# Kernel tuning notes

Hardware: AMD Instinct MI355X
Metric: run time of the kernel (lower is better)

## Reference

```python
import jax, jax.numpy as jnp
from jax import lax
import numpy as np

D_MODEL = 1024
BATCH = 16
SEQ = 256
DEPTH = 4
DEC_BATCH = 2
DEC_SEQ = 1024
PAST_LEN = 512

GRID_W = 64
HEAD_DIM = 64
H_RWKV = 4
H_NA = 4
H_GQA = 8
H_GQA_KV = 2
GQA_GROUP = H_GQA // H_GQA_KV
W_RWKV = H_RWKV * HEAD_DIM
W_NA = H_NA * HEAD_DIM
W_GQA = H_GQA * HEAD_DIM
W_GQA_KV = H_GQA_KV * HEAD_DIM
LORA_W = 64
LORA_A = 64
LORA_G = 128
SHORT_CONV = 3
RWKV_IN = 3 * W_RWKV + 2 * LORA_W + 2 * LORA_A + LORA_G
NA_IN = 3 * W_NA
GQA_IN = W_GQA + 2 * W_GQA_KV
D_IN = RWKV_IN + NA_IN + GQA_IN
NA_ROWS = 8
NA_COLS = 16
Q_BLOCK = 128
ROPE_BASE = 10000.0
ROPE_FREQ = HEAD_DIM // 4
D_FF = ((8 * D_MODEL + 3 * 256 - 1) // (3 * 256)) * 256
DEEPNORM_ALPHA = (2 * DEPTH) ** 0.25
DEEPNORM_BETA = (8 * DEPTH) ** -0.25
LN_EPS = 1e-5
RMS_EPS = 1e-6
GN_EPS = 64e-5
NEG_INF = -1e30


def _layer_norm(x, w, b):
    xf = x.astype(jnp.float32)
    mu = jnp.mean(xf, -1, keepdims=True)
    var = jnp.mean(jnp.square(xf - mu), -1, keepdims=True)
    return ((xf - mu) * lax.rsqrt(var + LN_EPS) * w + b).astype(x.dtype)


def _rms_norm(x, w):
    xf = x.astype(jnp.float32)
    return (xf * lax.rsqrt(jnp.mean(xf * xf, -1, keepdims=True) + RMS_EPS) * w).astype(x.dtype)


def _axial_rope(x):
    t = jnp.arange(x.shape[1])
    inv = ROPE_BASE ** (-jnp.arange(ROPE_FREQ, dtype=jnp.float32) / ROPE_FREQ)

    def rotate(xa, pos):
        ang = pos.astype(jnp.float32)[:, None] * inv
        cos, sin = jnp.cos(ang)[None, :, None, :], jnp.sin(ang)[None, :, None, :]
        x1 = xa[..., :ROPE_FREQ].astype(jnp.float32)
        x2 = xa[..., ROPE_FREQ:].astype(jnp.float32)
        return jnp.concatenate([x1 * cos - x2 * sin, x2 * cos + x1 * sin], -1)

    half = HEAD_DIM // 2
    out = jnp.concatenate([rotate(x[..., :half], t // GRID_W), rotate(x[..., half:], t % GRID_W)], -1)
    return out.astype(x.dtype)


def _blocked_attention(q, k, v):
    b, lq, hk, g, d = q.shape
    qb = jnp.moveaxis(q.reshape(b, lq // Q_BLOCK, Q_BLOCK, hk, g, d), 1, 0)

    def block(qi):
        s = jnp.einsum('bqhgd,bkhd->bhgqk', qi, k).astype(jnp.float32) * d ** -0.5
        p = jax.nn.softmax(s, axis=-1).astype(v.dtype)
        return jnp.einsum('bhgqk,bkhd->bqhgd', p, v)

    o = lax.map(block, qb)
    return jnp.moveaxis(o, 0, 1).reshape(b, lq, hk * g * d)


def _neighbourhood_attention(q, k, v, k_ctx, v_ctx, rpb):
    b, s, h, d = q.shape
    rows = s // GRID_W
    kh = min(NA_ROWS, rows)
    qg = q.reshape(b, rows, GRID_W, h, d)
    kg = k.reshape(b, rows, GRID_W, h, d)
    vg = v.reshape(b, rows, GRID_W, h, d)
    r = jnp.arange(rows)
    row_idx = jnp.clip(r - kh // 2, 0, rows - kh)[:, None] + jnp.arange(kh)[None, :]
    kb = jnp.take(kg, row_idx, axis=1)
    vb = jnp.take(vg, row_idx, axis=1)
    col = jnp.arange(GRID_W)
    c0 = jnp.clip(col - NA_COLS // 2, 0, GRID_W - NA_COLS)
    in_win = (col[None, :] >= c0[:, None]) & (col[None, :] < c0[:, None] + NA_COLS)
    dr = row_idx - r[:, None] + NA_ROWS - 1
    dc = jnp.clip(col[None, :] - col[:, None], 1 - NA_COLS, NA_COLS - 1) + NA_COLS - 1
    bias = rpb[:, dr[:, None, :, None], dc[None, :, None, :]].astype(jnp.float32)
    scale = d ** -0.5
    s_nb = jnp.einsum('brqhd,brjchd->bhrqjc', qg, kb).astype(jnp.float32) * scale + bias
    s_nb = jnp.where(in_win[:, None, :], s_nb, NEG_INF)
    s_ctx = jnp.einsum('brqhd,bkhd->bhrqk', qg, k_ctx).astype(jnp.float32) * scale
    n_nb = kh * GRID_W
    p = jax.nn.softmax(jnp.concatenate([s_nb.reshape(b, h, rows, GRID_W, n_nb), s_ctx], -1), axis=-1)
    p = p.astype(v.dtype)
    o = (jnp.einsum('bhrqjc,brjchd->brqhd', p[..., :n_nb].reshape(b, h, rows, GRID_W, kh, GRID_W), vb)
         + jnp.einsum('bhrqk,bkhd->brqhd', p[..., n_nb:], v_ctx))
    return o.reshape(b, s, h * d)


def _short_conv(x, w):
    n = x.shape[1]
    xp = jnp.pad(x, ((0, 0), (SHORT_CONV // 2, SHORT_CONV // 2), (0, 0)))
    return sum(xp[:, j:j + n] * w[j] for j in range(SHORT_CONV))


def _wkv_scan(s0, r, w, kk, a, k, v, reverse):
    def step(s, inp):
        r_t, w_t, kk_t, a_t, k_t, v_t = inp
        sk = jnp.einsum('bhvk,bhk->bhv', s, kk_t)
        s = (s * w_t[:, :, None, :] - sk[..., None] * (a_t * kk_t)[:, :, None, :]
             + v_t[..., None] * k_t[:, :, None, :])
        return s, jnp.einsum('bhvk,bhk->bhv', s, r_t)

    xs = tuple(jnp.moveaxis(t, 1, 0) for t in (r, w, kk, a, k, v))
    s_fin, o = lax.scan(step, s0, xs, reverse=reverse)
    return s_fin, jnp.moveaxis(o, 0, 1)


def _rwkv_mix(feat, s0_f, s0_b, p):
    conv, w0, w2, a0, a2, g2, k_k, k_a, r_k, lnx_w, lnx_b = p
    b, n, _ = feat.shape
    f = _short_conv(feat, conv).astype(jnp.float32)
    o1, o2, o3 = W_RWKV, 2 * W_RWKV, 3 * W_RWKV
    o4 = o3 + 2 * LORA_W
    o5 = o4 + 2 * LORA_A
    r, k, v = f[..., :o1], f[..., o1:o2], f[..., o2:o3]
    wd = f[..., o3:o4].reshape(b, n, 2, LORA_W)
    ad = f[..., o4:o5].reshape(b, n, 2, LORA_A)
    gd = f[..., o5:]
    log_w = -jax.nn.softplus(-(w0 + jnp.einsum('bndr,drc->bndc', jnp.tanh(wd), w2))) - 0.5
    decay = jnp.exp(-jnp.exp(log_w))
    a = jax.nn.sigmoid(a0 + jnp.einsum('bndr,drc->bndc', ad, a2))
    g = jax.nn.sigmoid(gd) @ g2
    heads = lambda t: t.reshape(t.shape[:-1] + (H_RWKV, HEAD_DIM))
    kk = heads(k * k_k)
    kk = kk / jnp.maximum(jnp.sqrt(jnp.sum(kk * kk, -1, keepdims=True)), 1e-12)
    k_dir = heads(k[:, :, None, :] * (1 + (a - 1) * k_a))
    decay, a = heads(decay), heads(a)
    r_h, v_h = heads(r), heads(v)
    s_f, o_f = _wkv_scan(s0_f.astype(jnp.float32), r_h, decay[:, :, 0], kk, a[:, :, 0], k_dir[:, :, 0], v_h, False)
    s_b, o_b = _wkv_scan(s0_b.astype(jnp.float32), r_h, decay[:, :, 1], kk, a[:, :, 1], k_dir[:, :, 1], v_h, True)
    o = o_f + o_b
    mu = jnp.mean(o, -1, keepdims=True)
    var = jnp.mean(jnp.square(o - mu), -1, keepdims=True)
    o = ((o - mu) * lax.rsqrt(var + GN_EPS)).reshape(b, n, W_RWKV) * lnx_w + lnx_b
    bonus = jnp.sum(r_h * (k_dir[:, :, 0] + k_dir[:, :, 1]) * r_k, -1, keepdims=True) * v_h
    y = (o + bonus.reshape(b, n, W_RWKV)) * g
    return y.astype(feat.dtype), s_f, s_b


def _layer(x, mod, shared, cached):
    (w_in, rwkv_p, rpb, q_norm, k_norm, w_out, ln1_w, ln1_b, w_ffn_in, w_ffn_out, ln2_w, ln2_b) = shared
    shift1, scale1, gate1, shift2, scale2, gate2 = jnp.split(mod, 6, axis=-1)
    b, n = x.shape[:2]
    proj = (x * (1 + scale1) + shift1) @ w_in
    f_rwkv = proj[..., :RWKV_IN]
    f_na = proj[..., RWKV_IN:RWKV_IN + NA_IN].reshape(b, n, 3, H_NA, HEAD_DIM)
    na_q, na_k, na_v = f_na[:, :, 0], f_na[:, :, 1], f_na[:, :, 2]
    f_g = proj[..., RWKV_IN + NA_IN:]
    g_q = _rms_norm(f_g[..., :W_GQA].reshape(b, n, H_GQA, HEAD_DIM), q_norm)
    g_k = _rms_norm(f_g[..., W_GQA:W_GQA + W_GQA_KV].reshape(b, n, H_GQA_KV, HEAD_DIM), k_norm)
    g_v = f_g[..., W_GQA + W_GQA_KV:].reshape(b, n, H_GQA_KV, HEAD_DIM)
    if cached is None:
        s0 = jnp.zeros((b, H_RWKV, HEAD_DIM, HEAD_DIM), jnp.float32)
        o_rwkv, s_f, s_b = _rwkv_mix(f_rwkv, s0, s0, rwkv_p)
        o_na = _blocked_attention(na_q[:, :, :, None], na_k, na_v)
        o_g = _blocked_attention(g_q.reshape(b, n, H_GQA_KV, GQA_GROUP, HEAD_DIM), g_k, g_v)
        ctx_tensors = (jnp.stack([s_f, s_b], 1).astype(x.dtype), na_k, na_v, g_k, g_v)
    else:
        s0_f, s0_b, na_k_ctx, na_v_ctx, g_k_ctx, g_v_ctx = cached
        o_rwkv, _, _ = _rwkv_mix(f_rwkv, s0_f, s0_b, rwkv_p)
        o_na = _neighbourhood_attention(na_q, na_k, na_v, na_k_ctx, na_v_ctx, rpb)
        g_q = _axial_rope(g_q)
        g_k = _axial_rope(g_k)
        keys = jnp.concatenate([g_k_ctx.astype(g_k.dtype), g_k], 1)
        vals = jnp.concatenate([g_v_ctx.astype(g_v.dtype), g_v], 1)
        o_g = _blocked_attention(g_q.reshape(b, n, H_GQA_KV, GQA_GROUP, HEAD_DIM), keys, vals)
        ctx_tensors = None
    mix = jnp.concatenate([o_rwkv, o_na, o_g], -1) @ w_out
    x = _layer_norm(DEEPNORM_ALPHA * x + gate1 * mix, ln1_w, ln1_b)
    gate, up = jnp.split((x * (1 + scale2) + shift2) @ w_ffn_in, 2, axis=-1)
    x = _layer_norm(DEEPNORM_ALPHA * x + gate2 * ((jax.nn.silu(gate) * up) @ w_ffn_out), ln2_w, ln2_b)
    return x, ctx_tensors


def setup_inputs(seed: int = 0) -> dict:
    key = jax.random.key(seed)
    ks = iter(jax.random.split(key, 40))
    nrm = lambda shape, s=1.0: s * jax.random.normal(next(ks), shape, jnp.float32)
    D = D_MODEL
    conv_base = jnp.asarray(np.array([0.25, 0.5, 0.25], np.float32))[None, :, None]
    return {
        'x_prompt': nrm((BATCH, SEQ, D)),
        'x_sample': nrm((DEC_BATCH, DEC_SEQ, D)),
        'state_rwkv': nrm((DEC_BATCH, DEPTH, 2, H_RWKV, HEAD_DIM, HEAD_DIM), 0.5),
        'cache_na_k': nrm((DEC_BATCH, DEPTH, PAST_LEN, H_NA, HEAD_DIM)),
        'cache_na_v': nrm((DEC_BATCH, DEPTH, PAST_LEN, H_NA, HEAD_DIM)),
        'cache_gqa_k': nrm((DEC_BATCH, DEPTH, PAST_LEN, H_GQA_KV, HEAD_DIM)),
        'cache_gqa_v': nrm((DEC_BATCH, DEPTH, PAST_LEN, H_GQA_KV, HEAD_DIM)),
        'c': nrm((DEC_BATCH, D)),
        'c_ctx': nrm((D,)),
        'w_mod': nrm((DEPTH, D, 6 * D), 0.5 * D ** -0.5),
        'b_mod': nrm((DEPTH, 6 * D), 0.02),
        'w_in': nrm((DEPTH, D, D_IN), D ** -0.5),
        'rwkv_conv': conv_base + nrm((DEPTH, SHORT_CONV, RWKV_IN), 0.1),
        'rwkv_w0': nrm((DEPTH, 2, W_RWKV), 0.5),
        'rwkv_w2': nrm((DEPTH, 2, LORA_W, W_RWKV), 0.5 * LORA_W ** -0.5),
        'rwkv_a0': nrm((DEPTH, 2, W_RWKV), 0.5),
        'rwkv_a2': nrm((DEPTH, 2, LORA_A, W_RWKV), 0.5 * LORA_A ** -0.5),
        'rwkv_g2': nrm((DEPTH, LORA_G, W_RWKV), LORA_G ** -0.5),
# ... rest of the reference not shown
```

## Files before the change

kernel.hip:

```cpp
#include <hip/hip_runtime.h>
#include <hip/hip_cooperative_groups.h>
#include <cstdio>
#include <cstdint>
#include <cstring>
namespace cg = cooperative_groups;

#ifndef REPMASK
#define REPMASK 0
#endif
#ifndef REPSLOT
#define REPSLOT -1
#endif
#ifndef PREPVAR
#define PREPVAR 0
#endif
#ifndef SCANVAR
#define SCANVAR 0
#endif
#ifndef REPVAR
#define REPVAR 0
#endif
#ifndef MEGA
#define MEGA 1
#endif
// ... 319 lines not shown
        if (m < 2) {
          const float* src = p.in[m == 0 ? 14 : 16] + (size_t)l * 32768;
          for (int i0 = tid; i0 < 32768; i0 += 256 * 16) {
            float v[16];
#pragma unroll
            for (int u = 0; u < 16; ++u) { const int idx = i0 + 256 * u; const int d = idx >> 14, cch = (idx >> 6) & 255, r = idx & 63; v[u] = src[(d * 64 + r) * 256 + cch]; }
#pragma unroll
            for (int u = 0; u < 16; ++u) dst[i0 + 256 * u] = f2bf(v[u]);
          }
        } else {
          const float* src = p.in[17] + (size_t)l * 32768;
          for (int i0 = tid; i0 < 32768; i0 += 256 * 16) {
            float v[16];
#pragma unroll
            for (int u = 0; u < 16; ++u) { const int idx = i0 + 256 * u; const int cch = idx >> 7, j = idx & 127; v[u] = src[j * 256 + cch]; }
#pragma unroll
            for (int u = 0; u < 16; ++u) dst[i0 + 256 * u] = f2bf(v[u]);
          }
        }
      }
    }
  }
  {
    float* tile = reinterpret_cast<float*>(smem);
    const int NT = 4 * 3040;
    float4 cur0, cur1, cur2, cur3;
    const float* src; u16* dst; int K, N, mat, k0, n0;
#define TR_DECODE(TR) { const int l_ = (TR) / 3040; int r_ = (TR) % 3040; int kt_, nt_; \
      if (r_ < 672) { mat = 0; K = 1024; N = 2688; src = p.in[11] + (size_t)l_ * K * N; dst = p.winT + (size_t)l_ * N * K; kt_ = r_ / 42; nt_ = r_ % 42; } \
      else if (r_ < 928) { r_ -= 672; mat = 1; K = 1024; N = 1024; src = p.in[26] + (size_t)l_ * K * N; dst = p.woutT + (size_t)l_ * N * K; kt_ = r_ / 16; nt_ = r_ % 16; } \
      else if (r_ < 2336) { r_ -= 928; mat = 2; K = 1024; N = 5632; src = p.in[29] + (size_t)l_ * K * N; dst = p.wfiT + (size_t)l_ * N * K; kt_ = r_ / 88; nt_ = r_ % 88; } \
      else { r_ -= 2336; mat = 3; K = 2816; N = 1024; src = p.in[30] + (size_t)l_ * K * N; dst = p.wfoT + (size_t)l_ * N * K; kt_ = r_ / 16; nt_ = r_ % 16; } \
      k0 = kt_ * 64; n0 = nt_ * 64; }
#define TR_LOAD(V, I) V = *reinterpret_cast<const float4*>(src + (size_t)(k0 + (tid >> 4) + 16 * (I)) * N + n0 + (tid & 15) * 4);
#define TR_PUT(V, I) { const int kr_ = (tid >> 4) + 16 * (I), c4_ = (tid & 15) * 4; \
      tile[kr_ * 65 + c4_ + 0] = V.x; tile[kr_ * 65 + c4_ + 1] = V.y; tile[kr_ * 65 + c4_ + 2] = V.z; tile[kr_ * 65 + c4_ + 3] = V.w; }
    int tr = bid;
    if (tr < NT) { TR_DECODE(tr) TR_LOAD(cur0, 0) TR_LOAD(cur1, 1) TR_LOAD(cur2, 2) TR_LOAD(cur3, 3) }
    for (; tr < NT; tr += nblk) {
      TR_PUT(cur0, 0) TR_PUT(cur1, 1) TR_PUT(cur2, 2) TR_PUT(cur3, 3)
      if (tr + nblk < NT) { TR_DECODE(tr + nblk) TR_LOAD(cur0, 0) TR_LOAD(cur1, 1) TR_LOAD(cur2, 2) TR_LOAD(cur3, 3) }
      TR_DECODE(tr)
      __syncthreads();
#pragma unroll
      for (int i = 0; i < 2; ++i) {
        const int idx = tid + 256 * i, nl = idx >> 3, kc = idx & 7;
        int n = n0 + nl;
        if (mat == 2) { const int isup = n >= DFF ? 1 : 0; const int j = n - isup * DFF; n = (j >> 4) * 32 + isup * 16 + (j & 15); }
        float v[8];
#pragma unroll
        for (int jj = 0; jj < 8; ++jj) v[jj] = tile[(kc * 8 + jj) * 65 + nl];
        pack8_store(dst + (size_t)n * K + k0 + kc * 8, v);
      }
      __syncthreads();
    }
#undef TR_DECODE
#undef TR_LOAD
#undef TR_PUT
  }
}

__device__ void modreduce_phase(const Params& p, int bid, int nblk, int tidx) {
  for (int idx = bid * 256 + tidx; idx < 18432; idx += nblk * 256) {
    const int l = idx / 4608, rem = idx % 4608, mr = rem / 1536, c4 = (rem % 1536) * 4;
    float4 a = *reinterpret_cast<const float4*>(p.in[10] + (size_t)l * 6144 + c4);
    for (int k8 = 0; k8 < 32; k8 += 8) {
      float4 v[8];
#pragma unroll
      for (int u = 0; u < 8; ++u) v[u] = *reinterpret_cast<const float4*>(p.modp + (size_t)((l * 32 + k8 + u) * 3 + mr) * 6144 + c4);
#pragma unroll
      for (int u = 0; u < 8; ++u) { a.x += v[u].x; a.y += v[u].y; a.z += v[u].z; a.w += v[u].w; }
    }
    *reinterpret_cast<float4*>(p.mod + (size_t)(l * 3 + mr) * 6144 + c4) = a;
  }
}

template <int MODE>
__device__ void ln_phase(const Params& p, int layer, int bid, int nblk, int tidx) {
  const int lane = tidx & 63, wid = tidx >> 6;
  const bool fin = (MODE == 2 && layer == 3);
  const float* lw = (MODE == 1 ? p.in[27] : p.in[31]) + (size_t)layer * DM;
  const float* lb = (MODE == 1 ? p.in[28] : p.in[32]) + (size_t)layer * DM;
  const int ml = (MODE == 2) ? (layer + 1 < 4 ? layer + 1 : 3) : layer;
  const int which = (MODE == 1) ? 3 : 0;
#define LN_SRC(ROW) (MODE == 0 ? ((ROW) < NCTX ? p.in[0] + (size_t)(ROW) * DM : p.in[1] + (size_t)((ROW) - NCTX) * DM) : p.Y + (size_t)(ROW) * DM)
  float4 nv0, nv1, nv2, nv3;
  int it = bid;
  if (it < NTOK / 4) {
    const float4* s4 = reinterpret_cast<const float4*>(LN_SRC(it * 4 + wid));
    nv0 = s4[lane]; nv1 = s4[lane + 64]; nv2 = s4[lane + 128]; nv3 = s4[lane + 192];
  }
  for (; it < NTOK / 4; it += nblk) {
    const int row = it * 4 + wid;
    float4 v[4] = {nv0, nv1, nv2, nv3};
    if (it + nblk < NTOK / 4) {
      const float4* s4 = reinterpret_cast<const float4*>(LN_SRC((it + nblk) * 4 + wid));
      nv0 = s4[lane]; nv1 = s4[lane + 64]; nv2 = s4[lane + 128]; nv3 = s4[lane + 192];
    }
    float4 w4[4], b4[4], s4v[4], c4v[4];
    const float* sh = p.mod + ((size_t)(ml * 3 + modrow_of(row)) * 6 + which) * 1024;
    const float* sc = sh + 1024;
#pragma unroll
    for (int i = 0; i < 4; ++i) {
      if (MODE != 0) { w4[i] = reinterpret_cast<const float4*>(lw)[lane + 64 * i]; b4[i] = reinterpret_cast<const float4*>(lb)[lane + 64 * i]; }
      if (!fin) { s4v[i] = reinterpret_cast<const float4*>(sh)[lane + 64 * i]; c4v[i] = reinterpret_cast<const float4*>(sc)[lane + 64 * i]; }
    }
    if (MODE != 0) {
      float s = 0.f;
#pragma unroll
      for (int i = 0; i < 4; ++i) s += v[i].x + v[i].y + v[i].z + v[i].w;
      const float mu = wave_sum(s) * (1.f / 1024.f);
      float q = 0.f;
#pragma unroll
      for (int i = 0; i < 4; ++i) {
        v[i].x -= mu; v[i].y -= mu; v[i].z -= mu; v[i].w -= mu;
        q += v[i].x * v[i].x + v[i].y * v[i].y + v[i].z * v[i].z + v[i].w * v[i].w;
      }
      const float rstd = rsqrtf(wave_sum(q) * (1.f / 1024.f) + 1e-5f);
#pragma unroll
      for (int i = 0; i < 4; ++i) {
        v[i].x = v[i].x * rstd * w4[i].x + b4[i].x; v[i].y = v[i].y * rstd * w4[i].y + b4[i].y;
        v[i].z = v[i].z * rstd * w4[i].z + b4[i].z; v[i].w = v[i].w * rstd * w4[i].w + b4[i].w;
      }
    }
    float* xdst = (MODE == 1 ? p.X1 : p.X) + (size_t)row * DM;
#pragma unroll
    for (int i = 0; i < 4; ++i) reinterpret_cast<float4*>(xdst)[lane + 64 * i] = v[i];
    if (fin) {
      float* o = row < NCTX ? p.out_yp + (size_t)row * DM : p.out_ys + (size_t)(row - NCTX) * DM;
#pragma unroll
      for (int i = 0; i < 4; ++i) reinterpret_cast<float4*>(o)[lane + 64 * i] = v[i];
    } else {
      u16* adst = p.A + (size_t)row * DM;
#pragma unroll
      for (int i = 0; i < 4; ++i) {
        uint2 pk;
        pk.x = pack2(v[i].x * (1.f + c4v[i].x) + s4v[i].x, v[i].y * (1.f + c4v[i].y) + s4v[i].y);
        pk.y = pack2(v[i].z * (1.f + c4v[i].z) + s4v[i].z, v[i].w * (1.f + c4v[i].w) + s4v[i].w);
        reinterpret_cast<uint2*>(adst)[lane + 64 * i] = pk;
      }
    }
  }
#undef LN_SRC
}

#define FLD 772
#define LLD 392
__device__ void prep_phase(const Params& p, int layer, char* smem, int bid, int nblk, int tidx, int rep) {
  const int pv_ = rep ? PREPVAR : 0;
  float* F = reinterpret_cast<float*>(smem);
  u16* LIb = reinterpret_cast<u16*>(smem + 16 * FLD * 4);
  const float* cw = p.in[12] + (size_t)layer * 3 * 1152;
  const u16* LW = p.loraT + (size_t)layer * 98304;
  for (int it = bid; it < NTOK / 16; it += nblk) {
    int tid = tidx;
    asm volatile("" : "+v"(tid));
    const int lane = tid & 63, wid = tid >> 6, fr = lane & 15, fq = lane >> 4;
    const int tok0 = it * 16;
    int b, tpos0, L;
    const bool isctx = tok0 < NCTX;
    if (isctx) { b = tok0 >> 8; tpos0 = tok0 & 255; L = 256; }
    else { const int tl = tok0 - NCTX; b = tl >> 10; tpos0 = tl & 1023; L = 1024; }
#pragma unroll 1
    for (int cg = tid; cg < 288; cg += 256) {
      const int c = cg * 4;
      const float4 w0 = *reinterpret_cast<const float4*>(cw + c);
      const float4 w1 = *reinterpret_cast<const float4*>(cw + 1152 + c);
      const float4 w2 = *reinterpret_cast<const float4*>(cw + 2304 + c);
      const float* pr = p.PROJ + (size_t)tok0 * DIN + c;
      float4 x[18];
#pragma unroll
      for (int i = 0; i < 18; ++i) {
        const int tpos = tpos0 + i - 1;
        x[i] = (tpos >= 0 && tpos < L) ? *reinterpret_cast<const float4*>(pr + (ptrdiff_t)(i - 1) * DIN) : make_float4(0.f, 0.f, 0.f, 0.f);
      }
#pragma unroll
      for (int tt = 0; tt < 16; ++tt) {
        float4 f;
        f.x = w0.x * x[tt].x + w1.x * x[tt + 1].x + w2.x * x[tt + 2].x;
        f.y = w0.y * x[tt].y + w1.y * x[tt + 1].y + w2.y * x[tt + 2].y;
        f.z = w0.z * x[tt].z + w1.z * x[tt + 1].z + w2.z * x[tt + 2].z;
        f.w = w0.w * x[tt].w + w1.w * x[tt + 1].w + w2.w * x[tt + 2].w;
        if (c < 768) { *reinterpret_cast<float4*>(F + tt * FLD + c) = f; }
        else {
          const int cc = c - 768;
          if (cc < 128) { f.x = tanhf(f.x); f.y = tanhf(f.y); f.z = tanhf(f.z); f.w = tanhf(f.w); }
          else if (cc >= 256) { f.x = sigmoidf_(f.x); f.y = sigmoidf_(f.y); f.z = sigmoidf_(f.z); f.w = sigmoidf_(f.w); }
          uint2 pk; pk.x = pack2(f.x, f.y); pk.y = pack2(f.z, f.w);
          *reinterpret_cast<uint2*>(LIb + tt * LLD + cc) = pk;
        }
      }
    }
    __syncthreads();
    f32x4 acc[5][4];
#pragma unroll
    for (int g = 0; g < 5; ++g)
#pragma unroll
      for (int nf = 0; nf < 4; ++nf) acc[g][nf] = (f32x4){0.f, 0.f, 0.f, 0.f};
    if (pv_ != 2 && pv_ != 3) {
#pragma unroll
    for (int g = 0; g < 4; ++g) {
      const u16* wt = LW + (size_t)g * 16384;
#pragma unroll
      for (int ks = 0; ks < 2; ++ks) {
        const bf16x8 xb = *reinterpret_cast<const bf16x8*>(LIb + fr * LLD + g * 64 + ks * 32 + fq * 8);
#pragma unroll
        for (int nf = 0; nf < 4; ++nf) {
          const bf16x8 wa = *reinterpret_cast<const bf16x8*>(wt + (size_t)(64 * wid + 16 * nf + fr) * 64 + ks * 32 + fq * 8);
          acc[g][nf] = __builtin_amdgcn_mfma_f32_16x16x32_bf16(wa, xb, acc[g][nf], 0, 0, 0);
        }
      }
      __builtin_amdgcn_sched_barrier(0);
    }
    {
      const u16* wt = LW + 65536;
#pragma unroll
      for (int ks = 0; ks < 4; ++ks) {
        const bf16x8 xb = *reinterpret_cast<const bf16x8*>(LIb + fr * LLD + 256 + ks * 32 + fq * 8);
#pragma unroll
        for (int nf = 0; nf < 4; ++nf) {
          const bf16x8 wa = *reinterpret_cast<const bf16x8*>(wt + (size_t)(64 * wid + 16 * nf + fr) * 128 + ks * 32 + fq * 8);
          acc[4][nf] = __builtin_amdgcn_mfma_f32_16x16x32_bf16(wa, xb, acc[4][nf], 0, 0, 0);
        }
        if (ks == 1) __builtin_amdgcn_sched_barrier(0);
      }
      __builtin_amdgcn_sched_barrier(0);
    }
    }
    if (pv_ != 2 && pv_ != 3) {
#ifndef NO_C
    {
      const int tok = tok0 + fr;
      float ss = 0.f, bs = 0.f;
#pragma unroll
      for (int nf = 0; nf < 4; ++nf) {
        const int c0 = 64 * wid + 16 * nf + 4 * fq;
        const float4 r4 = *reinterpret_cast<const float4*>(F + fr * FLD + c0);
        const float4 k4 = *reinterpret_cast<const float4*>(F + fr * FLD + 256 + c0);
        const float4 w00 = *reinterpret_cast<const float4*>(p.in[13] + (size_t)layer * 512 + c0);
        const float4 w01 = *reinterpret_cast<const float4*>(p.in[13] + (size_t)layer * 512 + 256 + c0);
        const float4 a00 = *reinterpret_cast<const float4*>(p.in[15] + (size_t)layer * 512 + c0);
        const float4 a01 = *reinterpret_cast<const float4*>(p.in[15] + (size_t)layer * 512 + 256 + c0);
        const float4 kkw = *reinterpret_cast<const float4*>(p.in[18] + (size_t)layer * 256 + c0);
        const float4 kaw = *reinterpret_cast<const float4*>(p.in[19] + (size_t)layer * 256 + c0);
        const float4 rkw = *reinterpret_cast<const float4*>(p.in[20] + (size_t)layer * 256 + c0);
        const float rr[4] = {r4.x, r4.y, r4.z, r4.w}, kk_[4] = {k4.x, k4.y, k4.z, k4.w};
        const float w0a[4] = {w00.x, w00.y, w00.z, w00.w}, w0b[4] = {w01.x, w01.y, w01.z, w01.w};
        const float a0a[4] = {a00.x, a00.y, a00.z, a00.w}, a0b[4] = {a01.x, a01.y, a01.z, a01.w};
        const float kkw_[4] = {kkw.x, kkw.y, kkw.z, kkw.w}, kaw_[4] = {kaw.x, kaw.y, kaw.z, kaw.w}, rkw_[4] = {rkw.x, rkw.y, rkw.z, rkw.w};
#pragma unroll
        for (int r = 0; r < 4; ++r) {
          {
            const float z = -(w0a[r] + acc[0][nf][r]);
            const float sp = fmaxf(z, 0.f) + log1pf(__expf(-fabsf(z)));
            acc[0][nf][r] = __expf(-__expf(-sp - 0.5f));
          }
          {
            const float z = -(w0b[r] + acc[1][nf][r]);
            const float sp = fmaxf(z, 0.f) + log1pf(__expf(-fabsf(z)));
            acc[1][nf][r] = __expf(-__expf(-sp - 0.5f));
          }
          const float av0 = sigmoidf_(a0a[r] + acc[2][nf][r]);
          const float av1 = sigmoidf_(a0b[r] + acc[3][nf][r]);
          acc[2][nf][r] = av0; acc[3][nf][r] = av1;
          const float k = kk_[r];
          const float kq = k * kkw_[r];
          ss += kq * kq;
          const float kd0 = k * (1.f + (av0 - 1.f) * kaw_[r]);
          const float kd1 = k * (1.f + (av1 - 1.f) * kaw_[r]);
          bs += rr[r] * (kd0 + kd1) * rkw_[r];
        }
        __builtin_amdgcn_sched_barrier(0);
      }
      ss += __shfl_xor(ss, 16); ss += __shfl_xor(ss, 32);
      bs += __shfl_xor(bs, 16); bs += __shfl_xor(bs, 32);
      const float inrm = 1.f / fmaxf(sqrtf(ss), 1e-12f);
#pragma unroll
      for (int nf = 0; nf < 4; ++nf) {
        const int c0 = 64 * wid + 16 * nf + 4 * fq, n0 = 16 * nf + 4 * fq;
        const float4 r4 = *reinterpret_cast<const float4*>(F + fr * FLD + c0);
        const float4 k4 = *reinterpret_cast<const float4*>(F + fr * FLD + 256 + c0);
        const float4 v4 = *reinterpret_cast<const float4*>(F + fr * FLD + 512 + c0);
        const float4 kkw = *reinterpret_cast<const float4*>(p.in[18] + (size_t)layer * 256 + c0);
        const float4 kaw = *reinterpret_cast<const float4*>(p.in[19] + (size_t)layer * 256 + c0);
        const float kk_[4] = {k4.x, k4.y, k4.z, k4.w}, kkw_[4] = {kkw.x, kkw.y, kkw.z, kkw.w}, kaw_[4] = {kaw.x, kaw.y, kaw.z, kaw.w};
        float* sc = p.SC + ((size_t)(tok * 4 + wid) * 9) * 64 + n0;
        float kn[4], kd0[4], kd1[4];
#pragma unroll
        for (int r = 0; r < 4; ++r) {
          kn[r] = kk_[r] * kkw_[r] * inrm;
          kd0[r] = kk_[r] * (1.f + (acc[2][nf][r] - 1.f) * kaw_[r]);
          kd1[r] = kk_[r] * (1.f + (acc[3][nf][r] - 1.f) * kaw_[r]);
        }
        *reinterpret_cast<float4*>(sc) = r4;
        *reinterpret_cast<float4*>(sc + 64) = make_float4(kn[0], kn[1], kn[2], kn[3]);
        *reinterpret_cast<float4*>(sc + 128) = v4;
        *reinterpret_cast<float4*>(sc + 192) = make_float4(acc[0][nf][0], acc[0][nf][1], acc[0][nf][2], acc[0][nf][3]);
        *reinterpret_cast<float4*>(sc + 256) = make_float4(acc[2][nf][0] * kn[0], acc[2][nf][1] * kn[1], acc[2][nf][2] * kn[2], acc[2][nf][3] * kn[3]);
        *reinterpret_cast<float4*>(sc + 320) = make_float4(kd0[0], kd0[1], kd0[2], kd0[3]);
        *reinterpret_cast<float4*>(sc + 384) = make_float4(acc[1][nf][0], acc[1][nf][1], acc[1][nf][2], acc[1][nf][3]);
        *reinterpret_cast<float4*>(sc + 448) = make_float4(acc[3][nf][0] * kn[0], acc[3][nf][1] * kn[1], acc[3][nf][2] * kn[2], acc[3][nf][3] * kn[3]);
        *reinterpret_cast<float4*>(sc + 512) = make_float4(kd1[0], kd1[1], kd1[2], kd1[3]);
        *reinterpret_cast<float4*>(p.G + (size_t)tok * 256 + c0) = make_float4(acc[4][nf][0], acc[4][nf][1], acc[4][nf][2], acc[4][nf][3]);
        *reinterpret_cast<float4*>(p.BV + (size_t)tok * 256 + c0) = make_float4(bs * v4.x, bs * v4.y, bs * v4.z, bs * v4.w);
        __builtin_amdgcn_sched_barrier(0);
      }
    }
#endif
    }
    if (pv_ != 1) {
#ifndef NO_D
    {
      const int tok = tid >> 4, g8 = tid & 15, tokg = tok0 + tok, tpos = tpos0 + tok;
      const int tkey = isctx ? tpos : 512 + tpos;
      const float* pr = p.PROJ + (size_t)tokg * DIN;
#pragma unroll
      for (int hh = 0; hh < 2; ++hh) {
        const int g = g8 + 16 * hh, c0 = g * 8, hd = c0 >> 6, d0 = c0 & 63;
        const float4 qa = *reinterpret_cast<const float4*>(pr + 1152 + c0), qb = *reinterpret_cast<const float4*>(pr + 1152 + c0 + 4);
        const float4 ka = *reinterpret_cast<const float4*>(pr + 1408 + c0), kb2 = *reinterpret_cast<const float4*>(pr + 1408 + c0 + 4);
        const float qv[8] = {qa.x * QSCALE, qa.y * QSCALE, qa.z * QSCALE, qa.w * QSCALE, qb.x * QSCALE, qb.y * QSCALE, qb.z * QSCALE, qb.w * QSCALE};
        const float kv[8] = {ka.x, ka.y, ka.z, ka.w, kb2.x, kb2.y, kb2.z, kb2.w};
        if (isctx) {
          float* ok = p.out_nak + ((size_t)(b * 4 + layer) * 256 + tpos) * 256 + c0;
          *reinterpret_cast<float4*>(ok) = ka; *reinterpret_cast<float4*>(ok + 4) = kb2;
          pack8_store(p.QNc + (size_t)tokg * 256 + c0, qv);
          pack8_store(p.KNc + (size_t)(b * 4 + hd) * 16384 + kf_off(tkey, d0), kv);
        } else {
          pack8_store(p.QNl + (size_t)(tokg - NCTX) * 256 + c0, qv);
          pack8_store(p.KNl + ((size_t)((layer * 2 + b) * 4 + hd)) * 98304 + kf_off(tkey, d0), kv);
        }
      }
#pragma unroll
      for (int hh = 0; hh < 5; ++hh) {
        const bool isk = (hh == 4);
        const int g = isk ? g8 : g8 + 16 * hh, d0 = (g & 7) * 8, hd = g >> 3;
        const float* src = pr + (isk ? 2432 : 1920) + g * 8;
        const float4 xa = *reinterpret_cast<const float4*>(src), xb = *reinterpret_cast<const float4*>(src + 4);
        const float* nw = (isk ? p.in[25] : p.in[24]) + (size_t)layer * 64 + d0;
        const float4 na = *reinterpret_cast<const float4*>(nw), nb = *reinterpret_cast<const float4*>(nw + 4);
        float x[8] = {xa.x, xa.y, xa.z, xa.w, xb.x, xb.y, xb.z, xb.w};
        const float nrm[8] = {na.x, na.y, na.z, na.w, nb.x, nb.y, nb.z, nb.w};
        float ss = 0.f;
#pragma unroll
        for (int e = 0; e < 8; ++e) ss += x[e] * x[e];
        ss += dpp_mov<0xB1>(ss); ss += dpp_mov<0x4E>(ss); ss += dpp_mov<0x141>(ss);
        const float rs = rsqrtf(ss * (1.f / 64.f) + 1e-6f);
#pragma unroll
        for (int e = 0; e < 8; ++e) x[e] = x[e] * rs * nrm[e];
        if (isk && isctx) {
          float* ok = p.out_gk + ((size_t)(b * 4 + layer) * 256 + tpos) * 128 + g * 8;
          *reinterpret_cast<float4*>(ok) = make_float4(x[0], x[1], x[2], x[3]);
          *reinterpret_cast<float4*>(ok + 4) = make_float4(x[4], x[5], x[6], x[7]);
        }
        if (!isctx) {
          const int pos = (d0 < 32) ? (tpos >> 6) : (tpos & 63);
          const float4* rt = reinterpret_cast<const float4*>(p.rope + (size_t)(pos * 16 + (d0 & 15)) * 2);
          const float4 r0 = rt[0], r1 = rt[1], r2 = rt[2], r3 = rt[3];
          const float cs[8] = {r0.x, r0.z, r1.x, r1.z, r2.x, r2.z, r3.x, r3.z};
          const float sn[8] = {r0.y, r0.w, r1.y, r1.w, r2.y, r2.w, r3.y, r3.w};
          const float sg = (d0 & 16) ? 1.f : -1.f;
#pragma unroll
          for (int e = 0; e < 8; ++e) { const float pe = dpp_mov<0x4E>(x[e]); x[e] = x[e] * cs[e] + sg * pe * sn[e]; }
        }
        if (!isk) {
#pragma unroll
          for (int e = 0; e < 8; ++e) x[e] *= QSCALE;
          if (isctx) pack8_store(p.QGc + (size_t)tokg * 512 + g * 8, x);
          else pack8_store(p.QGl + (size_t)(tokg - NCTX) * 512 + g * 8, x);
        } else {
          if (isctx) pack8_store(p.KGc + (size_t)(b * 2 + hd) * 16384 + kf_off(tkey, d0), x);
          else pack8_store(p.KGl + ((size_t)((layer * 2 + b) * 2 + hd)) * 98304 + kf_off(tkey, d0), x);
        }
      }
    }
    const int c = tid;
#pragma unroll
    for (int half = 0; half < 2; ++half) {
      float vv[8];
#pragma unroll
      for (int t8 = 0; t8 < 8; ++t8) {
        const int tt = half * 8 + t8, tokn = tok0 + tt;
        const float v = p.PROJ[(size_t)tokn * DIN + 1664 + c];
        vv[t8] = v;
        if (isctx) p.out_nav[((size_t)(b * 4 + layer) * 256 + tpos0 + tt) * 256 + c] = v;
      }
      if (isctx) pack44_store(p.VNtc + (size_t)(b * 4 + (c >> 6)) * 16384, tpos0 + half * 8, c & 63, vv);
      else pack44_store(p.VNtl + ((size_t)((layer * 2 + b) * 4 + (c >> 6))) * 98304, 512 + tpos0 + half * 8, c & 63, vv);
    }
    if (wid >= 2) {
      const int cv = c - 128;
#pragma unroll
      for (int half = 0; half < 2; ++half) {
        float vv[8];
#pragma unroll
        for (int t8 = 0; t8 < 8; ++t8) {
          const int tt = half * 8 + t8, tokn = tok0 + tt;
          const float v = p.PROJ[(size_t)tokn * DIN + 2560 + cv];
          vv[t8] = v;
          if (isctx) p.out_gv[((size_t)(b * 4 + layer) * 256 + tpos0 + tt) * 128 + cv] = v;
        }
        if (isctx) pack44_store(p.VGtc + (size_t)(b * 2 + (cv >> 6)) * 16384, tpos0 + half * 8, cv & 63, vv);
        else pack44_store(p.VGtl + ((size_t)((layer * 2 + b) * 2 + (cv >> 6))) * 98304, 512 + tpos0 + half * 8, cv & 63, vv);
      }
    }
#endif
    }
    __syncthreads();
  }
}

#define ATT_LOAD(KF, VF, CI) { \
    const int ci_ = min((CI), nt - 1); \
    int kb_; \
    if (ci_ < nd) kb_ = ci_ * 32; \
    else { const int e_ = ci_ - nd; const int j_ = (ncc == 2) ? (e_ >> 1) : e_; const int cc_ = cc0 + ((ncc == 2) ? (e_ & 1) : 0); kb_ = 512 + (rb + j_) * 64 + cc_ * 32; } \
    const u16* kp_ = Kb + (size_t)(kb_ >> 4) * 1024 + lane * 8; \
    KF##00 = *reinterpret_cast<const bf16x8*>(kp_); \
    KF##01 = *reinterpret_cast<const bf16x8*>(kp_ + 512); \
    KF##10 = *reinterpret_cast<const bf16x8*>(kp_ + 1024); \
    KF##11 = *reinterpret_cast<const bf16x8*>(kp_ + 1536); \
    const u16* vp_ = Vt + (size_t)(kb_ >> 5) * 2048 + lane * 8; \
    VF##0 = *reinterpret_cast<const bf16x8*>(vp_); \
    VF##1 = *reinterpret_cast<const bf16x8*>(vp_ + 512); \
    VF##2 = *reinterpret_cast<const bf16x8*>(vp_ + 1024); \
    VF##3 = *reinterpret_cast<const bf16x8*>(vp_ + 1536); }

#define ATT_PV(DT, VV) { \
    o[DT][0] *= alpha; o[DT][1] *= alpha; o[DT][2] *= alpha; o[DT][3] *= alpha; \
    o[DT] = __builtin_amdgcn_mfma_f32_16x16x32_bf16(VV, pf.v, o[DT], 0, 0, 0); }

#define ATT_COMPUTE(KF, VF, CI) { \
    const int ci_ = (CI); \
    f32x4 s0 = (f32x4){0.f, 0.f, 0.f, 0.f}, s1 = (f32x4){0.f, 0.f, 0.f, 0.f}; \
    s0 = __builtin_amdgcn_mfma_f32_16x16x32_bf16(KF##00, qf0, s0, 0, 0, 0); \
    s0 = __builtin_amdgcn_mfma_f32_16x16x32_bf16(KF##01, qf1, s0, 0, 0, 0); \
    s1 = __builtin_amdgcn_mfma_f32_16x16x32_bf16(KF##10, qf0, s1, 0, 0, 0); \
    s1 = __builtin_amdgcn_mfma_f32_16x16x32_bf16(KF##11, qf1, s1, 0, 0, 0); \
    float sv[8] = {s0[0], s0[1], s0[2], s0[3], s1[0], s1[1], s1[2], s1[3]}; \
    bool ok[8]; \
    _Pragma("unroll") for (int e = 0; e < 8; ++e) ok[e] = true; \
    if (ci_ >= nd) { \
      const int e_ = ci_ - nd; const int j_ = (ncc == 2) ? (e_ >> 1) : e_; const int cc_ = cc0 + ((ncc == 2) ? (e_ & 1) : 0); \
      const int dr_ = rb + j_ - grow + 7; \
      const int cq = cq0 + fr, c0 = min(max(cq - 8, 0), 48); \
      _Pragma("unroll") for (int e = 0; e < 8; ++e) { \
        const int ck = cc_ * 32 + 16 * (e >> 2) + 4 * fq + (e & 3); \
        ok[e] = (ck >= c0) && (ck < c0 + 16); \
        const int dc = min(max(ck - cq, -15), 15) + 15; \
        const float bias = rpb[dr_ * 31 + dc] * LOG2E; \
        sv[e] = ok[e] ? sv[e] + bias : -1e30f; \
      } \
    } \
    float mx = fmaxf(fmaxf(fmaxf(sv[0], sv[1]), fmaxf(sv[2], sv[3])), fmaxf(fmaxf(sv[4], sv[5]), fmaxf(sv[6], sv[7]))); \
    mx = fmaxf(mx, __shfl_xor(mx, 16)); \
    mx = fmaxf(mx, __shfl_xor(mx, 32)); \
    const float mn = fmaxf(m, mx); \
    const float alpha = exp2f(m - mn); \
    m = mn; \
    float ps = 0.f; \
    _Pragma("unroll") for (int e = 0; e < 8; ++e) { sv[e] = ok[e] ? exp2f(sv[e] - mn) : 0.f; ps += sv[e]; } \
    l = l * alpha + ps; \
    union { bf16x8 v; unsigned u[4]; } pf; \
// ... 329 lines not shown
```

Baseline: 2.288 ms.

## Split prep phase into RWKV and attention work items; double-buffer LoRA weight loads

The prep loop now runs twice as many work items: the first half does the RWKV short-conv, LoRA MFMAs and decay math, and the second half does the NA/GQA part, which spreads work across more blocks. The LoRA weight fragments are loaded into two alternating register buffers, so the next group's loads are issued while the current group's MFMAs run. The per-layer small parameter vectors are staged once into shared memory instead of being re-read from global memory per fragment. This adds register pressure from the double buffers, duplicates the per-item setup, and relies on the shared-memory offset at 61952 not overlapping other buffers.

Measured after the change: 2.238 ms. -2.2%, faster.

```diff
diff --git a/kernel.hip b/kernel.hip
--- a/kernel.hip
+++ b/kernel.hip
@@ -495,7 +495,9 @@
   u16* LIb = reinterpret_cast<u16*>(smem + 16 * FLD * 4);
   const float* cw = p.in[12] + (size_t)layer * 3 * 1152;
   const u16* LW = p.loraT + (size_t)layer * 98304;
-  for (int it = bid; it < NTOK / 16; it += nblk) {
+  for (int it2 = bid; it2 < 2 * (NTOK / 16); it2 += nblk) {
+    const bool doR = it2 < NTOK / 16;
+    const int it = doR ? it2 : it2 - NTOK / 16;
     int tid = tidx;
     asm volatile("" : "+v"(tid));
     const int lane = tid & 63, wid = tid >> 6, fr = lane & 15, fq = lane >> 4;
@@ -504,6 +506,13 @@
     const bool isctx = tok0 < NCTX;
     if (isctx) { b = tok0 >> 8; tpos0 = tok0 & 255; L = 256; }
     else { const int tl = tok0 - NCTX; b = tl >> 10; tpos0 = tl & 1023; L = 1024; }
+    if (doR) {
+    {
+      float* PRM = reinterpret_cast<float*>(smem + 61952);
+      PRM[tid] = p.in[13][(size_t)layer * 512 + tid]; PRM[256 + tid] = p.in[13][(size_t)layer * 512 + 256 + tid];
+      PRM[512 + tid] = p.in[15][(size_t)layer * 512 + tid]; PRM[768 + tid] = p.in[15][(size_t)layer * 512 + 256 + tid];
+      PRM[1024 + tid] = p.in[18][(size_t)layer * 256 + tid]; PRM[1280 + tid] = p.in[19][(size_t)layer * 256 + tid]; PRM[1536 + tid] = p.in[20][(size_t)layer * 256 + tid];
+    }
 #pragma unroll 1
     for (int cg = tid; cg < 288; cg += 256) {
       const int c = cg * 4;
@@ -541,37 +550,30 @@
 #pragma unroll
       for (int nf = 0; nf < 4; ++nf) acc[g][nf] = (f32x4){0.f, 0.f, 0.f, 0.f};
     if (pv_ != 2 && pv_ != 3) {
-#pragma unroll
-    for (int g = 0; g < 4; ++g) {
-      const u16* wt = LW + (size_t)g * 16384;
-#pragma unroll
-      for (int ks = 0; ks < 2; ++ks) {
-        const bf16x8 xb = *reinterpret_cast<const bf16x8*>(LIb + fr * LLD + g * 64 + ks * 32 + fq * 8);
-#pragma unroll
-        for (int nf = 0; nf < 4; ++nf) {
-          const bf16x8 wa = *reinterpret_cast<const bf16x8*>(wt + (size_t)(64 * wid + 16 * nf + fr) * 64 + ks * 32 + fq * 8);
-          acc[g][nf] = __builtin_amdgcn_mfma_f32_16x16x32_bf16(wa, xb, acc[g][nf], 0, 0, 0);
-        }
-      }
-      __builtin_amdgcn_sched_barrier(0);
-    }
+#define PB_LOAD(W, GI) { const u16* wt_ = (GI) < 4 ? LW + (size_t)(GI) * 16384 : LW + 65536; const int rs_ = (GI) < 4 ? 64 : 128; const int ko_ = (GI) < 4 ? 0 : ((GI) - 4) * 64; \
+      _Pragma("unroll") for (int ks_ = 0; ks_ < 2; ++ks_) _Pragma("unroll") for (int nf_ = 0; nf_ < 4; ++nf_) \
+        W[ks_ * 4 + nf_] = *reinterpret_cast<const bf16x8*>(wt_ + (size_t)(64 * wid + 16 * nf_ + fr) * rs_ + ko_ + ks_ * 32 + fq * 8); }
+#define PB_MMA(W, GI) { const int ai_ = (GI) < 4 ? (GI) : 4; const int xo_ = (GI) < 4 ? (GI) * 64 : 256 + ((GI) - 4) * 64; \
+      _Pragma("unroll") for (int ks_ = 0; ks_ < 2; ++ks_) { \
+        const bf16x8 xb_ = *reinterpret_cast<const bf16x8*>(LIb + fr * LLD + xo_ + ks_ * 32 + fq * 8); \
+        _Pragma("unroll") for (int nf_ = 0; nf_ < 4; ++nf_) acc[ai_][nf_] = __builtin_amdgcn_mfma_f32_16x16x32_bf16(W[ks_ * 4 + nf_], xb_, acc[ai_][nf_], 0, 0, 0); } \
+      __builtin_amdgcn_sched_barrier(0); }
     {
-      const u16* wt = LW + 65536;
-#pragma unroll
-      for (int ks = 0; ks < 4; ++ks) {
-        const bf16x8 xb = *reinterpret_cast<const bf16x8*>(LIb + fr * LLD + 256 + ks * 32 + fq * 8);
-#pragma unroll
-        for (int nf = 0; nf < 4; ++nf) {
-          const bf16x8 wa = *reinterpret_cast<const bf16x8*>(wt + (size_t)(64 * wid + 16 * nf + fr) * 128 + ks * 32 + fq * 8);
-          acc[4][nf] = __builtin_amdgcn_mfma_f32_16x16x32_bf16(wa, xb, acc[4][nf], 0, 0, 0);
-        }
-        if (ks == 1) __builtin_amdgcn_sched_barrier(0);
-      }
-      __builtin_amdgcn_sched_barrier(0);
-    }
+      bf16x8 wA[8], wB[8];
+      PB_LOAD(wA, 0)
+      PB_LOAD(wB, 1) PB_MMA(wA, 0)
+      PB_LOAD(wA, 2) PB_MMA(wB, 1)
+      PB_LOAD(wB, 3) PB_MMA(wA, 2)
+      PB_LOAD(wA, 4) PB_MMA(wB, 3)
+      PB_LOAD(wB, 5) PB_MMA(wA, 4)
+      PB_MMA(wB, 5)
+    }
+#undef PB_LOAD
+#undef PB_MMA
     }
     if (pv_ != 2 && pv_ != 3) {
 #ifndef NO_C
+    const float* PRM = reinterpret_cast<const float*>(smem + 61952);
     {
       const int tok = tok0 + fr;
       float ss = 0.f, bs = 0.f;
@@ -580,13 +582,13 @@
         const int c0 = 64 * wid + 16 * nf + 4 * fq;
         const float4 r4 = *reinterpret_cast<const float4*>(F + fr * FLD + c0);
         const float4 k4 = *reinterpret_cast<const float4*>(F + fr * FLD + 256 + c0);
-        const float4 w00 = *reinterpret_cast<const float4*>(p.in[13] + (size_t)layer * 512 + c0);
-        const float4 w01 = *reinterpret_cast<const float4*>(p.in[13] + (size_t)layer * 512 + 256 + c0);
-        const float4 a00 = *reinterpret_cast<const float4*>(p.in[15] + (size_t)layer * 512 + c0);
-        const float4 a01 = *reinterpret_cast<const float4*>(p.in[15] + (size_t)layer * 512 + 256 + c0);
-        const float4 kkw = *reinterpret_cast<const float4*>(p.in[18] + (size_t)layer * 256 + c0);
-        const float4 kaw = *reinterpret_cast<const float4*>(p.in[19] + (size_t)layer * 256 + c0);
-        const float4 rkw = *reinterpret_cast<const float4*>(p.in[20] + (size_t)layer * 256 + c0);
+        const float4 w00 = *reinterpret_cast<const float4*>(PRM + c0);
+        const float4 w01 = *reinterpret_cast<const float4*>(PRM + 256 + c0);
+        const float4 a00 = *reinterpret_cast<const float4*>(PRM + 512 + c0);
+        const float4 a01 = *reinterpret_cast<const float4*>(PRM + 768 + c0);
+        const float4 kkw = *reinterpret_cast<const float4*>(PRM + 1024 + c0);
+        const float4 kaw = *reinterpret_cast<const float4*>(PRM + 1280 + c0);
+        const float4 rkw = *reinterpret_cast<const float4*>(PRM + 1536 + c0);
         const float rr[4] = {r4.x, r4.y, r4.z, r4.w}, kk_[4] = {k4.x, k4.y, k4.z, k4.w};
         const float w0a[4] = {w00.x, w00.y, w00.z, w00.w}, w0b[4] = {w01.x, w01.y, w01.z, w01.w};
         const float a0a[4] = {a00.x, a00.y, a00.z, a00.w}, a0b[4] = {a01.x, a01.y, a01.z, a01.w};
@@ -624,8 +626,8 @@
         const float4 r4 = *reinterpret_cast<const float4*>(F + fr * FLD + c0);
         const float4 k4 = *reinterpret_cast<const float4*>(F + fr * FLD + 256 + c0);
         const float4 v4 = *reinterpret_cast<const float4*>(F + fr * FLD + 512 + c0);
-        const float4 kkw = *reinterpret_cast<const float4*>(p.in[18] + (size_t)layer * 256 + c0);
-        const float4 kaw = *reinterpret_cast<const float4*>(p.in[19] + (size_t)layer * 256 + c0);
+        const float4 kkw = *reinterpret_cast<const float4*>(PRM + 1024 + c0);
+        const float4 kaw = *reinterpret_cast<const float4*>(PRM + 1280 + c0);
         const float kk_[4] = {k4.x, k4.y, k4.z, k4.w}, kkw_[4] = {kkw.x, kkw.y, kkw.z, kkw.w}, kaw_[4] = {kaw.x, kaw.y, kaw.z, kaw.w};
         float* sc = p.SC + ((size_t)(tok * 4 + wid) * 9) * 64 + n0;
         float kn[4], kd0[4], kd1[4];
@@ -651,7 +653,8 @@
     }
 #endif
     }
-    if (pv_ != 1) {
+    }
+    if (!doR && pv_ != 1) {
 #ifndef NO_D
     {
       const int tok = tid >> 4, g8 = tid & 15, tokg = tok0 + tok, tpos = tpos0 + tok;
```
